# Kernel tuning notes

Hardware: AMD Instinct MI355X
Metric: run time of the kernel (lower is better)

Reference implementation:

```python
import math
import jax, jax.numpy as jnp
from jax import lax

D_MODEL = 1024
BATCH = 32
SEQ = 256
DEPTH = 2
DEC_BATCH = 2
DEC_SEQ = 2048
PAST_LEN = 512

GRID_W = 64
ROPE_THETA = 10000.0
NORM_EPS = 1e-6
Q_BLOCK = 128

D_MIX = D_MODEL
BRANCH = D_MIX // 4

HEAD_DIM = 64
GQA_HEADS = BRANCH // HEAD_DIM
GQA_KV_HEADS = GQA_HEADS // 2

GLA_HEADS = 4
GLA_DV = BRANCH // GLA_HEADS
GLA_DK = GLA_DV // 2
GLA_LR = 16
GLA_TAU = 16.0
GLA_CHUNK = 64

MLA_HEADS = 4
MLA_V = BRANCH // MLA_HEADS
MLA_NOPE = 64
MLA_ROPE = 32
MLA_Q_RANK = 3 * D_MODEL // 16
MLA_KV_RANK = D_MODEL // 8

SSD_HEADS = 4
SSD_HEAD_DIM = BRANCH // SSD_HEADS
SSD_GROUPS = 2
SSD_STATE = 64
SSD_CONV = 5
SSD_CHUNK = 64
SSD_CONV_CH = BRANCH + 2 * SSD_GROUPS * SSD_STATE

PROJ_SIZES = (
    GQA_HEADS * HEAD_DIM, GQA_KV_HEADS * HEAD_DIM, GQA_KV_HEADS * HEAD_DIM, BRANCH,
    GLA_HEADS * GLA_DK, GLA_HEADS * GLA_DK, GLA_HEADS * GLA_DV, 2 * GLA_LR, BRANCH,
    MLA_Q_RANK, MLA_KV_RANK, MLA_ROPE, BRANCH,
    BRANCH, SSD_CONV_CH, 2 * SSD_HEADS,
)
PROJ_SPLITS = tuple(sum(PROJ_SIZES[:i + 1]) for i in range(len(PROJ_SIZES) - 1))
PROJ_DIM = sum(PROJ_SIZES)


F32 = jnp.float32


def rms_norm(x, g):
    xf = x.astype(F32)
    y = xf * lax.rsqrt(jnp.mean(xf * xf, axis=-1, keepdims=True) + NORM_EPS)
    return (y * g.astype(F32)).astype(x.dtype)


def axial_rope_angles(n_tok, rot_dim):
    rows = n_tok // GRID_W
    row = jnp.repeat(jnp.arange(rows), GRID_W).astype(F32)
    col = jnp.tile(jnp.arange(GRID_W), rows).astype(F32)
    n_freq = rot_dim // 4
    inv = ROPE_THETA ** (-jnp.arange(n_freq, dtype=F32) / n_freq)
    ang = jnp.stack([row[:, None] * inv, col[:, None] * inv], axis=1)
    return jnp.cos(ang), jnp.sin(ang)


def apply_axial_rope(x, cos, sin):
    B, N, H, R = x.shape
    nf = R // 4
    xr = x.astype(F32).reshape(B, N, H, 2, 2, nf)
    x1, x2 = xr[..., 0, :], xr[..., 1, :]
    cs, sn = cos[None, :, None], sin[None, :, None]
    out = jnp.stack([x1 * cs - x2 * sn, x2 * cs + x1 * sn], axis=-2)
    return out.reshape(B, N, H, R).astype(x.dtype)


def block_attention(q, k, v, scale):
    B, Nq = q.shape[0], q.shape[1]
    nb = Nq // Q_BLOCK
    qb = q.reshape(B, nb, Q_BLOCK, *q.shape[2:]).swapaxes(0, 1)

    def one_block(qblk):
        s = jnp.einsum('bqhgd,bkhd->bhgqk', qblk, k, preferred_element_type=F32) * scale
        p = jax.nn.softmax(s, axis=-1)
        return jnp.einsum('bhgqk,bkhd->bqhgd', p.astype(v.dtype), v)

    o = lax.map(one_block, qb)
    return o.swapaxes(0, 1).reshape(B, Nq, q.shape[2], q.shape[3], v.shape[-1])


def centred_dwconv(x, w, b):
    out = lax.conv_general_dilated(
        x, w[:, None, :].astype(x.dtype), window_strides=(1,),
        padding=[(SSD_CONV // 2, SSD_CONV // 2)],
        dimension_numbers=('NWC', 'WIO', 'NWC'), feature_group_count=x.shape[-1])
    return out + b.astype(x.dtype)


def gla_chunked(q, k, v, logg, s0):
    B, N, H, dk = q.shape
    dv = v.shape[-1]
    C = GLA_CHUNK
    nc = N // C
    qc = q.astype(F32).reshape(B, nc, C, H, dk)
    kc = k.astype(F32).reshape(B, nc, C, H, dk)
    vc = v.astype(F32).reshape(B, nc, C, H, dv)
    b = jnp.cumsum(logg.astype(F32).reshape(B, nc, C, H, dk), axis=2)
    b_last = b[:, :, -1:]
    q_dec = qc * jnp.exp(b)
    k_in = kc * jnp.exp(-b)
    k_out = kc * jnp.exp(b_last - b)
    mask = jnp.tril(jnp.ones((C, C), bool))
    att = jnp.einsum('bnihd,bnjhd->bnhij', q_dec, k_in)
    att = jnp.where(mask, att, 0.0)
    o_intra = jnp.einsum('bnhij,bnjhe->bnihe', att, vc)
    chunk_upd = jnp.einsum('bnjhd,bnjhe->bnhde', k_out, vc)
    chunk_dec = jnp.exp(b_last[:, :, 0])

    def step(s, inp):
        qd, dec, upd = inp
        o = jnp.einsum('bihd,bhde->bihe', qd, s)
        return dec[..., None] * s + upd, o

    s_fin, o_inter = lax.scan(step, s0.astype(F32),
                              (q_dec.swapaxes(0, 1), chunk_dec.swapaxes(0, 1), chunk_upd.swapaxes(0, 1)))
    o = o_intra + o_inter.swapaxes(0, 1)
    return o.reshape(B, N, H, dv), s_fin


def ssd_chunked(x, dt, a, bm, cm, h0):
    B, N, H, P = x.shape
    G, S = bm.shape[2], bm.shape[3]
    R = H // G
    C = SSD_CHUNK
    nc = N // C
    xc = (x.astype(F32) * dt[..., None]).reshape(B, nc, C, G, R, P)
    cum = jnp.cumsum(a.reshape(B, nc, C, G, R), axis=2)
    bc = bm.astype(F32).reshape(B, nc, C, G, S)
    cc = cm.astype(F32).reshape(B, nc, C, G, S)
    causal = jnp.tril(jnp.ones((C, C), bool))[:, :, None, None]
    seg = cum[:, :, :, None] - cum[:, :, None, :]
    decay_ij = jnp.exp(jnp.where(causal, seg, -jnp.inf))
    scores = jnp.einsum('bnigs,bnjgs->bnijg', cc, bc)
    y_intra = jnp.einsum('bnijg,bnijgr,bnjgrp->bnigrp', scores, decay_ij, xc)
    decay_out = jnp.exp(cum[:, :, -1:] - cum)
    chunk_state = jnp.einsum('bnjgs,bnjgr,bnjgrp->bngrps', bc, decay_out, xc)
    chunk_decay = jnp.exp(cum[:, :, -1])

    def step(h, inp):
        c_n, cum_n, dec_n, st_n = inp
        y = jnp.einsum('bigs,bgrps->bigrp', c_n, h) * jnp.exp(cum_n)[..., None]
        return dec_n[..., None, None] * h + st_n, y

    h_fin, y_inter = lax.scan(step, h0.astype(F32).reshape(B, G, R, P, S),
                              (cc.swapaxes(0, 1), cum.swapaxes(0, 1), chunk_decay.swapaxes(0, 1), chunk_state.swapaxes(0, 1)))
    y = y_intra + y_inter.swapaxes(0, 1)
    return y.reshape(B, N, H, P), h_fin.reshape(B, H, P, S)


def flip(t):
    return jnp.flip(t, axis=1)


def trunk_layer(x, mod, p, cache):
    is_ctx = cache is None
    B, N, _ = x.shape
    dt_x = x.dtype
    shift, scale, gate = jnp.split(mod, 3, axis=-1)
    h = rms_norm(x, p['norm_pre']) * (1 + scale) + shift
    u = h @ p['w_in']
    (gq, gk, gv, ggate, lq, lk, lv, lglr, lgate, mcq, mckv, mkr, mgate, sz, sxbc, sdt) = jnp.split(u, PROJ_SPLITS, axis=-1)
    if not is_ctx:
        k_gqa_c, v_gqa_c, ckv_c, kr_c, s_gla_c, s_ssd_c = cache
        cos_h, sin_h = axial_rope_angles(N, HEAD_DIM)
        cos_r, sin_r = axial_rope_angles(N, MLA_ROPE)

    qa = rms_norm(gq.reshape(B, N, GQA_HEADS, HEAD_DIM), p['gqa_q_norm'])
    ka = rms_norm(gk.reshape(B, N, GQA_KV_HEADS, HEAD_DIM), p['gqa_k_norm'])
    va = gv.reshape(B, N, GQA_KV_HEADS, HEAD_DIM)
    if is_ctx:
        qa_use, ka_all, va_all = qa, ka, va
    else:
        qa_use = apply_axial_rope(qa, cos_h, sin_h)
        ka_all = jnp.concatenate([k_gqa_c.astype(dt_x), apply_axial_rope(ka, cos_h, sin_h)], axis=1)
        va_all = jnp.concatenate([v_gqa_c.astype(dt_x), va], axis=1)
    o_a = block_attention(qa_use.reshape(B, N, GQA_KV_HEADS, GQA_HEADS // GQA_KV_HEADS, HEAD_DIM),
                          ka_all, va_all, HEAD_DIM ** -0.5).reshape(B, N, BRANCH)
    o_a = o_a * jax.nn.silu(ggate)

    qb = lq.reshape(B, N, GLA_HEADS, GLA_DK) * (GLA_DK ** -0.5)
    kb = lk.reshape(B, N, GLA_HEADS, GLA_DK)
    vb = lv.reshape(B, N, GLA_HEADS, GLA_DV)
    glr = lglr.reshape(B, N, 2, GLA_LR).astype(F32)
    logg = jax.nn.log_sigmoid(jnp.einsum('bndr,dre->bnde', glr, p['gla_w_gate'].astype(F32))
                              + p['gla_b_gate'].astype(F32)) / GLA_TAU
    logg = logg.reshape(B, N, 2, GLA_HEADS, GLA_DK)
    s_gla0 = jnp.zeros((B, 2, GLA_HEADS, GLA_DK, GLA_DV), F32) if is_ctx else s_gla_c
    o_f, s_f = gla_chunked(qb, kb, vb, logg[:, :, 0], s_gla0[:, 0])
    o_bw, s_bw = gla_chunked(flip(qb), flip(kb), flip(vb), flip(logg[:, :, 1]), s_gla0[:, 1])
    o_gla = rms_norm(o_f + flip(o_bw), p['gla_norm']).reshape(B, N, BRANCH).astype(dt_x)
    o_b = o_gla * jax.nn.silu(lgate)

    cq = rms_norm(mcq, p['mla_q_norm'])
    qm = (cq @ p['mla_w_uq']).reshape(B, N, MLA_HEADS, MLA_NOPE + MLA_ROPE)
    q_nope, q_rope = qm[..., :MLA_NOPE], qm[..., MLA_NOPE:]
    ckv = rms_norm(mckv, p['mla_kv_norm'])
    if is_ctx:
        ckv_all, kr_all = ckv, mkr
    else:
        q_rope = apply_axial_rope(q_rope, cos_r, sin_r)
        kr_lat = apply_axial_rope(mkr[:, :, None, :], cos_r, sin_r)[:, :, 0]
        ckv_all = jnp.concatenate([ckv_c.astype(dt_x), ckv], axis=1)
        kr_all = jnp.concatenate([kr_c.astype(dt_x), kr_lat], axis=1)
    nk = ckv_all.shape[1]
    kvm = (ckv_all @ p['mla_w_ukv']).reshape(B, nk, MLA_HEADS, MLA_NOPE + MLA_V)
    k_nope, v_m = kvm[..., :MLA_NOPE], kvm[..., MLA_NOPE:]
    k_m = jnp.concatenate([k_nope, jnp.broadcast_to(kr_all[:, :, None, :], (B, nk, MLA_HEADS, MLA_ROPE))], axis=-1)
    q_m = jnp.concatenate([q_nope, q_rope], axis=-1)[:, :, :, None, :]
    o_c = block_attention(q_m, k_m, v_m, (MLA_NOPE + MLA_ROPE) ** -0.5).reshape(B, N, BRANCH)
    o_c = o_c * jax.nn.silu(mgate)

    xbc = jax.nn.silu(centred_dwconv(sxbc, p['ssd_conv_w'], p['ssd_conv_b']))
    xs, bs, cs = jnp.split(xbc, [BRANCH, BRANCH + SSD_GROUPS * SSD_STATE], axis=-1)
    xs = xs.reshape(B, N, SSD_HEADS, SSD_HEAD_DIM)
    bs = bs.reshape(B, N, SSD_GROUPS, SSD_STATE)
    cs = cs.reshape(B, N, SSD_GROUPS, SSD_STATE)
# ... rest of the reference not shown
```

## Files before the change

### kernel.hip

```cpp
#include <hip/hip_runtime.h>
#include <hip/hip_cooperative_groups.h>
#include <cstdio>
namespace cg = cooperative_groups;

typedef unsigned short u16;
using bf16x8 = __attribute__((ext_vector_type(8))) short;
using f32x4 = __attribute__((ext_vector_type(4))) float;
using u32x4 = __attribute__((ext_vector_type(4))) unsigned;
#define DI __device__ __forceinline__

static constexpr size_t WS_MOD = 0;
static constexpr size_t WS_BAR = 512ull << 10;
static constexpr size_t WS_WINT = 1ull << 20;
static constexpr size_t WS_WOUTT = WS_WINT + 2ull * 3072 * 1024 * 2;
static constexpr size_t WS_WUQT = WS_WOUTT + 2ull * 1024 * 1024 * 2;
static constexpr size_t WS_WUKVT = WS_WUQT + 2ull * 384 * 192 * 2;
static constexpr size_t WS_H = WS_WUKVT + 2ull * 512 * 128 * 2;
static constexpr size_t WS_U = WS_H + 12288ull * 1024 * 2;
static constexpr size_t WS_SIDE = WS_U + 12288ull * 3072 * 2;
static constexpr size_t WS_QG = WS_SIDE + 12288ull * 40 * 4;
static constexpr size_t WS_KG = WS_QG + 12288ull * 256 * 2;
static constexpr size_t WS_VGT = WS_KG + 13312ull * 128 * 2;
static constexpr size_t WS_QM = WS_VGT + 13312ull * 128 * 2;
static constexpr size_t WS_KM = WS_QM + 12288ull * 384 * 2;
// ... 246 lines not shown
        float4 g4 = ((const float4*)gate)[i * 64 + lane], n4 = ((const float4*)np)[i * 64 + lane];
        x[i].x += g4.x * (o[i].x * rr * n4.x); x[i].y += g4.y * (o[i].y * rr * n4.y);
        x[i].z += g4.z * (o[i].z * rr * n4.z); x[i].w += g4.w * (o[i].w * rr * n4.w);
        ntstore4(((float4*)(p.out + (size_t)row * 1024)) + i * 64 + lane, x[i]);
      }
    }
    if (l < 2) {
      float ss = 0;
#pragma unroll
      for (int i = 0; i < 4; ++i) ss += x[i].x * x[i].x + x[i].y * x[i].y + x[i].z * x[i].z + x[i].w * x[i].w;
      ss = wave_sum(ss);
      const float rr = rsqrtf(ss * (1.f / 1024.f) + EPS);
      const float* sh = MOD + (l * 3 + cond) * 3072; const float* sc = sh + 1024;
      const float* np = p.in[12] + l * 1024;
#pragma unroll
      for (int i = 0; i < 4; ++i) {
        float4 s4 = ((const float4*)sh)[i * 64 + lane], c4 = ((const float4*)sc)[i * 64 + lane], n4 = ((const float4*)np)[i * 64 + lane];
        st4bf(H + (size_t)row * 1024 + i * 256 + lane * 4,
              x[i].x * rr * n4.x * (1.f + c4.x) + s4.x, x[i].y * rr * n4.y * (1.f + c4.y) + s4.y,
              x[i].z * rr * n4.z * (1.f + c4.z) + s4.z, x[i].w * rr * n4.w * (1.f + c4.w) + s4.w);
      }
    }
  }
}

template <int MODE>
DI void gemm_tile(const u16* __restrict__ A, const u16* __restrict__ Bt, int mt, int nt, char* cout, float* side, char* smem) {
  u16* As = (u16*)smem;
  const int tid = otid(), lane = tid & 63, w = tid >> 6, r = lane & 15, g = lane >> 4;
  const int wm = w & 1, wn = w >> 1;
  constexpr int TI = MODE == 1 ? 3 : 4;
  constexpr int BMT = TI * 32, WMT = TI * 16;
  const u16* Ag = A + (size_t)(mt * BMT) * 1024;
  const u16* Bg = Bt + (size_t)(nt * 128) * 1024;
  f32x4 acc[4][TI];
#pragma unroll
  for (int i = 0; i < 4; ++i)
#pragma unroll
    for (int j = 0; j < TI; ++j) acc[i][j] = (f32x4){0.f, 0.f, 0.f, 0.f};
  u32x4 ra[2][TI], rb[2][4];
  float rrow[TI];
  if (MODE == 1) {
#pragma unroll
    for (int ti = 0; ti < TI; ++ti) { const float2 q = *(const float2*)(side + (size_t)(mt * BMT + wm * WMT + ti * 16 + r) * 2); rrow[ti] = rsqrtf((q.x + q.y) * (1.f / 256.f) + EPS); }
  }
  const int lrow = tid >> 3, lch = (tid & 7) * 8;
  const int lsw = ((tid & 7) ^ ((lrow >> 1) & 7)) * 8;
  const int rsw = (r >> 1) & 7;
#define G_LOAD(SET, KT) { _Pragma("unroll") for (int i = 0; i < 4; ++i) { if (i < TI) ra[SET][i < TI ? i : 0] = *(const u32x4*)(Ag + (size_t)(lrow + 32 * i) * 1024 + (KT) * 64 + lch); rb[SET][i] = *(const u32x4*)(Bg + (size_t)(lrow + 32 * i) * 1024 + (KT) * 64 + lch); } }
#define G_STORE(SET, BUFI) { u16* as_ = As + (BUFI) * (256 * 64); u16* bs_ = as_ + 128 * 64; _Pragma("unroll") for (int i = 0; i < 4; ++i) { if (i < TI) *(u32x4*)(as_ + (lrow + 32 * i) * 64 + lsw) = ra[SET][i < TI ? i : 0]; *(u32x4*)(bs_ + (lrow + 32 * i) * 64 + lsw) = rb[SET][i]; } }
#define G_COMPUTE(BUFI) { const u16* as_ = As + (BUFI) * (256 * 64); const u16* bs_ = as_ + 128 * 64; \
    _Pragma("unroll") for (int s = 0; s < 2; ++s) { bf16x8 wf[4], xf[TI]; const int co = ((s * 4 + g) ^ rsw) * 8; \
      _Pragma("unroll") for (int i = 0; i < 4; ++i) { wf[i] = ldfrag(bs_ + (wn * 64 + i * 16 + r) * 64 + co); if (i < TI) xf[i < TI ? i : 0] = ldfrag(as_ + (wm * WMT + i * 16 + r) * 64 + co); } \
      _Pragma("unroll") for (int ni = 0; ni < 4; ++ni) _Pragma("unroll") for (int ti = 0; ti < TI; ++ti) acc[ni][ti] = mfma(wf[ni], xf[ti], acc[ni][ti]); } }
  G_LOAD(0, 0)
  G_LOAD(1, 1)
  G_STORE(0, 0)
  __syncthreads();
  for (int kt = 0; kt < 16; kt += 2) {
    if (MODE == 1 && kt == 12) {
#pragma unroll
      for (int ni = 0; ni < 4; ++ni)
#pragma unroll
        for (int ti = 0; ti < TI; ++ti) acc[ni][ti] = acc[ni][ti] * (1.f / rrow[ti]);
    }
    if (kt + 2 < 16) G_LOAD(0, kt + 2)
    G_COMPUTE(0)
    G_STORE(1, 1)
    __syncthreads();
    if (kt + 3 < 16) G_LOAD(1, kt + 3)
    G_COMPUTE(1)
    if (kt + 2 < 16) G_STORE(0, 0)
    __syncthreads();
  }
#undef G_LOAD
#undef G_STORE
#undef G_COMPUTE
  u16* Cs = (u16*)smem;
#pragma unroll
  for (int ni = 0; ni < 4; ++ni)
#pragma unroll
    for (int ti = 0; ti < TI; ++ti) {
      f32x4 v = acc[ni][ti];
      if (MODE == 0) {
        const int tok = mt * BMT + wm * WMT + ti * 16 + r;
        const int n = nt * 128 + wn * 64 + ni * 16 + g * 4;
        if (n >= 1280 && n < 1312) *(float4*)(side + (size_t)tok * 40 + (n - 1280)) = make_float4(v[0], v[1], v[2], v[3]);
        if (n >= 2944 && n < 2952) *(float4*)(side + (size_t)tok * 40 + 32 + (n - 2944)) = make_float4(v[0], v[1], v[2], v[3]);
      } else {
        v = v * rrow[ti];
      }
      st4bf(Cs + (wm * WMT + ti * 16 + r) * 136 + wn * 64 + ni * 16 + g * 4, v[0], v[1], v[2], v[3]);
    }
  __syncthreads();
  {
    constexpr int LDC = MODE == 0 ? 3072 : 1024;
    u16* outp = (u16*)cout + (size_t)(mt * BMT) * LDC + nt * 128;
#pragma unroll
    for (int i = 0; i < TI * 2; ++i) {
      const int idx = tid + 256 * i, row = idx >> 4, chk = idx & 15;
      *(u32x4*)(outp + (size_t)row * LDC + chk * 8) = *(const u32x4*)(Cs + row * 136 + chk * 8);
    }
  }
  __syncthreads();
}

DI void vt_store_tile(const u16* tile, u16* vt_base, int nk, int key0) {
// ... 581 lines not shown
DI void d_attn(const P& p, int kind, int seqtok0, int kvoff, int nk, int h, int qt, char* smem) {
  const u16* U = (const u16*)(p.ws + WS_U); u16* Ocat = (u16*)(p.ws + WS_H);
  const int tokb = seqtok0 + qt * 128;
  if (kind == 0) {
    const u16* Qg = (const u16*)(p.ws + WS_QG); const u16* Kg = (const u16*)(p.ws + WS_KG); const u16* VgT = (const u16*)(p.ws + WS_VGT);
    attn_block<2>(Qg + h * 64, 256, Kg + (size_t)kvoff * 128 + (h >> 1) * 64, 128, VgT + (size_t)kvoff * 128 + (size_t)(h >> 1) * 64 * nk, nk, U + 512 + h * 64, Ocat + h * 64, tokb, smem);
  } else {
    const u16* Qm = (const u16*)(p.ws + WS_QM); const u16* Km = (const u16*)(p.ws + WS_KM); const u16* VmT = (const u16*)(p.ws + WS_VMT);
    attn_block<3>(Qm + h * 96, 384, Km + (size_t)kvoff * 384 + h * 96, 384, VmT + (size_t)kvoff * 256 + (size_t)h * 64 * nk, nk, U + 1920 + h * 64, Ocat + 512 + h * 64, tokb, smem);
  }
}

DI void d_gla(const P& p, int l, int tt, int h, char* smem) {
  const TI ti = tile_info(tt);
  const int t0 = ti.t0;
  float* CB = (float*)smem; float* TT = CB + 4096;
  u16* ATT = (u16*)smem;
  u16* Qd = (u16*)(TT + 64);
  u16* Kin = Qd + 2 * 64 * 40;
  u16* VT = Kin + 2 * 64 * 40;
  u16* ST = VT + 64 * 72;
  const u16* U = (const u16*)(p.ws + WS_U);
  const int tid = otid();
  {
    const float* src = (const float*)(p.ws + WS_CBG) + (size_t)(tt * 4 + h) * 4160;
#pragma unroll
    for (int i = 0; i < 4; ++i) *(float4*)(CB + (tid + 256 * i) * 4) = *(const float4*)(src + (tid + 256 * i) * 4);
    if (tid < 16) *(float4*)(TT + tid * 4) = *(const float4*)(src + 4096 + tid * 4);
  }
  __syncthreads();
  {
    const int tok = tid >> 2, sub = tid & 3;
    float q[8], k[8];
    ld8bf(U + (size_t)(t0 + tok) * 3072 + 768 + h * 32 + sub * 8, q);
    ld8bf(U + (size_t)(t0 + tok) * 3072 + 896 + h * 32 + sub * 8, k);
#pragma unroll
    for (int dir = 0; dir < 2; ++dir) {
      float qd[8], ki[8];
#pragma unroll
      for (int e = 0; e < 8; ++e) { const float cb = CB[(dir * 64 + tok) * 32 + sub * 8 + e]; qd[e] = q[e] * 0.17677669529f * __expf(cb); ki[e] = k[e] * __expf(-cb); }
      st4bf(Qd + (dir * 64 + tok) * 40 + sub * 8, qd[0], qd[1], qd[2], qd[3]); st4bf(Qd + (dir * 64 + tok) * 40 + sub * 8 + 4, qd[4], qd[5], qd[6], qd[7]);
      st4bf(Kin + (dir * 64 + tok) * 40 + sub * 8, ki[0], ki[1], ki[2], ki[3]); st4bf(Kin + (dir * 64 + tok) * 40 + sub * 8 + 4, ki[4], ki[5], ki[6], ki[7]);
    }
    const u16* vs = U + (size_t)(t0 + tok) * 3072 + 1024 + h * 64 + sub * 16;
    u32x4 v0 = *(const u32x4*)vs, v1 = *(const u32x4*)(vs + 8);
#pragma unroll
    for (int e = 0; e < 4; ++e) {
      VT[(sub * 16 + e * 2) * 72 + tok] = (u16)(v0[e] & 0xffffu); VT[(sub * 16 + e * 2 + 1) * 72 + tok] = (u16)(v0[e] >> 16);
      VT[(sub * 16 + 8 + e * 2) * 72 + tok] = (u16)(v1[e] & 0xffffu); VT[(sub * 16 + 8 + e * 2 + 1) * 72 + tok] = (u16)(v1[e] >> 16);
    }
  }
  {
    const int d = tid >> 3, e0 = (tid & 7) * 8;
    const float* GUPD = (const float*)(p.ws + WS_GUPD); const float* GDEC = (const float*)(p.ws + WS_GDEC);
#pragma unroll
    for (int dir = 0; dir < 2; ++dir) {
      float S[8];
      if (!ti.isctx) {
        const float* up = GUPD + (size_t)((tt * 2 + dir) * 4 + h) * 2048 + tid * 8;
        const float4 a = *(const float4*)up, b4 = *(const float4*)(up + 4);
        S[0] = a.x; S[1] = a.y; S[2] = a.z; S[3] = a.w; S[4] = b4.x; S[5] = b4.y; S[6] = b4.z; S[7] = b4.w;
      } else {
        const int npred = dir == 0 ? ti.c : 3 - ti.c;
        float4 ua[4], ub[4]; float dc[4];
#pragma unroll
        for (int q = 0; q < 4; ++q) {
          if (q <= npred) {
            const int cc = dir == 0 ? q : 3 - q;
            const int chunk = tt - ti.c + cc;
            dc[q] = GDEC[((chunk * 2 + dir) * 4 + h) * 32 + d];
            const float* up = GUPD + (size_t)((chunk * 2 + dir) * 4 + h) * 2048 + tid * 8;
            ua[q] = *(const float4*)up; ub[q] = *(const float4*)(up + 4);
          }
        }
#pragma unroll
        for (int e = 0; e < 8; ++e) S[e] = 0.f;
#pragma unroll
        for (int q = 0; q < 3; ++q) {
          if (q < npred) {
            S[0] = dc[q] * S[0] + ua[q].x; S[1] = dc[q] * S[1] + ua[q].y; S[2] = dc[q] * S[2] + ua[q].z; S[3] = dc[q] * S[3] + ua[q].w;
            S[4] = dc[q] * S[4] + ub[q].x; S[5] = dc[q] * S[5] + ub[q].y; S[6] = dc[q] * S[6] + ub[q].z; S[7] = dc[q] * S[7] + ub[q].w;
          }
        }
        if (npred == 3) {
          float* o = p.out + OUT_SG + (size_t)(((ti.b * 2 + l) * 2 + dir) * 4 + h) * 2048 + tid * 8;
          *(float4*)o = make_float4(dc[3] * S[0] + ua[3].x, dc[3] * S[1] + ua[3].y, dc[3] * S[2] + ua[3].z, dc[3] * S[3] + ua[3].w);
          *(float4*)(o + 4) = make_float4(dc[3] * S[4] + ub[3].x, dc[3] * S[5] + ub[3].y, dc[3] * S[6] + ub[3].z, dc[3] * S[7] + ub[3].w);
        }
      }
#pragma unroll
      for (int e = 0; e < 8; ++e) ST[(dir * 64 + e0 + e) * 40 + d] = f2bf(S[e]);
    }
  }
  __syncthreads();
  const int lane = tid & 63, w = tid >> 6, r = lane & 15, g = lane >> 4;
  f32x4 o[4];
#pragma unroll
  for (int e = 0; e < 4; ++e) o[e] = (f32x4){0.f, 0.f, 0.f, 0.f};
  for (int dir = 0; dir < 2; ++dir) {
    const bf16x8 bq = ldfrag(Qd + (dir * 64 + w * 16 + r) * 40 + g * 8);
    const int itok = w * 16 + r;
#pragma unroll
    for (int jt = 0; jt < 4; ++jt) {
      f32x4 s = mfma(ldfrag(Kin + (dir * 64 + jt * 16 + r) * 40 + g * 8), bq, (f32x4){0.f, 0.f, 0.f, 0.f});
      float v[4];
#pragma unroll
      for (int i = 0; i < 4; ++i) { const int j = jt * 16 + g * 4 + i; const bool keep = dir == 0 ? (j <= itok) : (j >= itok); v[i] = keep ? s[i] : 0.f; }
      st4bf(ATT + itok * 72 + jt * 16 + g * 4, v[0], v[1], v[2], v[3]);
    }
    __syncthreads();
#pragma unroll
    for (int s = 0; s < 2; ++s) {
      const bf16x8 bt = ldfrag(ATT + (w * 16 + r) * 72 + s * 32 + g * 8);
#pragma unroll
      for (int et = 0; et < 4; ++et) o[et] = mfma(ldfrag(VT + (et * 16 + r) * 72 + s * 32 + g * 8), bt, o[et]);
    }
#pragma unroll
    for (int et = 0; et < 4; ++et) o[et] = mfma(ldfrag(ST + (dir * 64 + et * 16 + r) * 40 + g * 8), bq, o[et]);
    __syncthreads();
  }
  float ss = 0;
#pragma unroll
  for (int et = 0; et < 4; ++et) ss += o[et][0] * o[et][0] + o[et][1] * o[et][1] + o[et][2] * o[et][2] + o[et][3] * o[et][3];
  ss = xsum16(ss); ss = xsum32(ss);
  const float rr = rsqrtf(ss * (1.f / 64.f) + EPS);
  const int t = t0 + w * 16 + r;
  u16* Ocat = (u16*)(p.ws + WS_H);
#pragma unroll
  for (int et = 0; et < 4; ++et) {
    const int e = et * 16 + g * 4;
    float gt[4]; ld4bf(U + (size_t)t * 3072 + 1312 + h * 64 + e, gt);
    const float4 gn = *(const float4*)(p.in[20] + l * 64 + e);
    st4bf(Ocat + (size_t)t * 1024 + 256 + h * 64 + e, o[et][0] * rr * gn.x * silu(gt[0]), o[et][1] * rr * gn.y * silu(gt[1]), o[et][2] * rr * gn.z * silu(gt[2]), o[et][3] * rr * gn.w * silu(gt[3]));
  }
  __syncthreads();
}

DI void d_ssd(const P& p, int l, int tt, int grp, char* smem) {
  const TI ti = tile_info(tt);
  const int t0 = ti.t0;
  u16* XsT = (u16*)smem;
  u16* Bm = XsT + 128 * 72;
// ... 28 lines not shown
      if (lane == 63) TOT[cb8] = v;
    }
  }
  float ss = 0;
  const int itok = w * 16 + r;
  const int t = t0 + itok;
  {
    f32x4 y[2][4];
#pragma unroll
    for (int a = 0; a < 2; ++a)
#pragma unroll
      for (int b = 0; b < 4; ++b) y[a][b] = (f32x4){0.f, 0.f, 0.f, 0.f};
    __syncthreads();
    {
      const int tok = tid >> 2, sub = tid & 3;
      const u16* xs = XBC + (size_t)(t0 + tok) * 512 + grp * 128 + sub * 32;
#pragma unroll
      for (int q = 0; q < 4; ++q) {
        u32x4 v = *(const u32x4*)(xs + q * 8);
#pragma unroll
        for (int e = 0; e < 4; ++e) { XsT[(sub * 32 + q * 8 + e * 2) * 72 + tok] = (u16)(v[e] & 0xffffu); XsT[(sub * 32 + q * 8 + e * 2 + 1) * 72 + tok] = (u16)(v[e] >> 16); }
      }
      const u16* bs = XBC + (size_t)(t0 + tok) * 512 + 256 + grp * 64 + sub * 16;
      *(u32x4*)(Bm + tok * 72 + sub * 16) = *(const u32x4*)bs; *(u32x4*)(Bm + tok * 72 + sub * 16 + 8) = *(const u32x4*)(bs + 8);
      const u16* cs = XBC + (size_t)(t0 + tok) * 512 + 384 + grp * 64 + sub * 16;
      *(u32x4*)(Cm + tok * 72 + sub * 16) = *(const u32x4*)cs; *(u32x4*)(Cm + tok * 72 + sub * 16 + 8) = *(const u32x4*)(cs + 8);
    }
    __syncthreads();
    f32x4 sc[4];
    const bf16x8 c0 = ldfrag(Cm + (w * 16 + r) * 72 + g * 8), c1 = ldfrag(Cm + (w * 16 + r) * 72 + 32 + g * 8);
#pragma unroll
    for (int jt = 0; jt < 4; ++jt) {
      sc[jt] = mfma(ldfrag(Bm + (jt * 16 + r) * 72 + g * 8), c0, (f32x4){0.f, 0.f, 0.f, 0.f});
      sc[jt] = mfma(ldfrag(Bm + (jt * 16 + r) * 72 + 32 + g * 8), c1, sc[jt]);
    }
#pragma unroll
    for (int hd = 0; hd < 2; ++hd) {
      const int head = grp * 2 + hd;
      for (int dir = 0; dir < 2; ++dir) {
        const int cb8 = dir * 4 + head;
        const float ci = CUM[cb8 * 64 + itok];
#pragma unroll
        for (int jt = 0; jt < 4; ++jt) {
          float v[4];
#pragma unroll
          for (int i = 0; i < 4; ++i) {
            const int j = jt * 16 + g * 4 + i; const bool keep = dir == 0 ? (j <= itok) : (j >= itok);
            v[i] = keep ? sc[jt][i] * __expf(ci - CUM[cb8 * 64 + j]) * DT[cb8 * 64 + j] : 0.f;
          }
          st4bf(M + itok * 72 + jt * 16 + g * 4, v[0], v[1], v[2], v[3]);
        }
        {
          const int pp = tid >> 2, s0 = (tid & 3) * 16;
          const float* SDEC = (const float*)(p.ws + WS_SDEC);
          for (int hf = 0; hf < 2; ++hf) {
            float hs[8];
            if (!ti.isctx) {
              const float* st = SST + (size_t)((tt * 2 + dir) * 4 + head) * 4096 + tid * 16 + hf * 8;
              const float4 a = ((const float4*)st)[0], b4 = ((const float4*)st)[1];
              hs[0] = a.x; hs[1] = a.y; hs[2] = a.z; hs[3] = a.w; hs[4] = b4.x; hs[5] = b4.y; hs[6] = b4.z; hs[7] = b4.w;
            } else {
              const int npred = dir == 0 ? ti.c : 3 - ti.c;
              float4 ua[4], ub[4]; float dc[4];
#pragma unroll
              for (int q = 0; q < 4; ++q) {
                if (q <= npred) {
                  const int cc = dir == 0 ? q : 3 - q;
                  const int chunk = tt - ti.c + cc;
                  dc[q] = SDEC[(chunk * 2 + dir) * 4 + head];
                  const float* st = SST + (size_t)((chunk * 2 + dir) * 4 + head) * 4096 + tid * 16 + hf * 8;
                  ua[q] = ((const float4*)st)[0]; ub[q] = ((const float4*)st)[1];
                }
              }
#pragma unroll
              for (int e = 0; e < 8; ++e) hs[e] = 0.f;
#pragma unroll
              for (int q = 0; q < 3; ++q) {
                if (q < npred) {
                  hs[0] = dc[q] * hs[0] + ua[q].x; hs[1] = dc[q] * hs[1] + ua[q].y; hs[2] = dc[q] * hs[2] + ua[q].z; hs[3] = dc[q] * hs[3] + ua[q].w;
                  hs[4] = dc[q] * hs[4] + ub[q].x; hs[5] = dc[q] * hs[5] + ub[q].y; hs[6] = dc[q] * hs[6] + ub[q].z; hs[7] = dc[q] * hs[7] + ub[q].w;
                }
              }
              if (npred == 3) {
                float* o = p.out + OUT_SS + (size_t)(((ti.b * 2 + l) * 2 + dir) * 4 + head) * 4096 + tid * 16 + hf * 8;
                ((float4*)o)[0] = make_float4(dc[3] * hs[0] + ua[3].x, dc[3] * hs[1] + ua[3].y, dc[3] * hs[2] + ua[3].z, dc[3] * hs[3] + ua[3].w);
                ((float4*)o)[1] = make_float4(dc[3] * hs[4] + ub[3].x, dc[3] * hs[5] + ub[3].y, dc[3] * hs[6] + ub[3].z, dc[3] * hs[7] + ub[3].w);
              }
            }
            st4bf(Hst + pp * 72 + s0 + hf * 8, hs[0], hs[1], hs[2], hs[3]); st4bf(Hst + pp * 72 + s0 + hf * 8 + 4, hs[4], hs[5], hs[6], hs[7]);
          }
        }
        __syncthreads();
        const float ei = __expf(ci);
        const bf16x8 m0 = ldfrag(M + (w * 16 + r) * 72 + g * 8), m1 = ldfrag(M + (w * 16 + r) * 72 + 32 + g * 8);
#pragma unroll
        for (int pt = 0; pt < 4; ++pt) {
          y[hd][pt] = mfma(ldfrag(XsT + (hd * 64 + pt * 16 + r) * 72 + g * 8), m0, y[hd][pt]);
          y[hd][pt] = mfma(ldfrag(XsT + (hd * 64 + pt * 16 + r) * 72 + 32 + g * 8), m1, y[hd][pt]);
          f32x4 tmp = mfma(ldfrag(Hst + (pt * 16 + r) * 72 + g * 8), c0, (f32x4){0.f, 0.f, 0.f, 0.f});
          tmp = mfma(ldfrag(Hst + (pt * 16 + r) * 72 + 32 + g * 8), c1, tmp);
          y[hd][pt] = y[hd][pt] + tmp * ei;
        }
        __syncthreads();
      }
      const float dsk = p.in[29][l * 4 + head];
#pragma unroll
      for (int pt = 0; pt < 4; ++pt) {
        float z[4]; ld4bf(U + (size_t)t * 3072 + 2176 + head * 64 + pt * 16 + g * 4, z);
        float v[4];
#pragma unroll
        for (int i = 0; i < 4; ++i) {
          v[i] = (y[hd][pt][i] + dsk * bf2f(XsT[(hd * 64 + pt * 16 + g * 4 + i) * 72 + itok])) * silu(z[i]);
          ss += v[i] * v[i];
        }
        const int c = head * 64 + pt * 16 + g * 4;
        const float4 gn = *(const float4*)(p.in[30] + l * 256 + c);
        st4bf((u16*)(p.ws + WS_H) + (size_t)t * 1024 + 768 + c, v[0] * gn.x, v[1] * gn.y, v[2] * gn.z, v[3] * gn.w);
      }
    }
  }
  ss = xsum16(ss); ss = xsum32(ss);
  if (g == 0) ((float*)(p.ws + WS_SSQ))[t * 2 + grp] = ss;
  __syncthreads();
}


DI void scan_latent_item(const P& p, int l, int L) {
  float* GUPD = (float*)(p.ws + WS_GUPD); const float* GDEC = (const float*)(p.ws + WS_GDEC);
  float* SST = (float*)(p.ws + WS_SST); const float* SDEC = (const float*)(p.ws + WS_SDEC);
  const int e = L % 1536; const int rest = L / 1536; const int head = rest & 3, dir = (rest >> 2) & 1, b = rest >> 3;
  const int tt0 = 128 + b * 32;
  const bool gla = e < 512;
  const int e4 = gla ? e * 4 : (e - 512) * 4;
  const int esz = gla ? 2048 : 4096;
  float* base = gla ? GUPD : SST;
  float4 S = *(const float4*)((gla ? p.in[7] : p.in[8]) + (size_t)(((b * 2 + l) * 2 + dir) * 4 + head) * esz + e4);
  for (int q0 = 0; q0 < 32; q0 += 16) {
    float4 u[16]; float dec[16];
    const int c0 = dir == 0 ? q0 : 31 - q0, cs = dir == 0 ? 1 : -1;
    float* upb = base + (size_t)(((tt0 + c0) * 2 + dir) * 4 + head) * esz + e4;
    const ptrdiff_t ust = (ptrdiff_t)cs * 8 * esz;
    const float* dcb = gla ? GDEC + (((tt0 + c0) * 2 + dir) * 4 + head) * 32 + (e4 >> 6) : SDEC + ((tt0 + c0) * 2 + dir) * 4 + head;
    const int dst = cs * (gla ? 256 : 8);
#pragma unroll
    for (int k = 0; k < 16; ++k) { u[k] = *(const float4*)(upb + k * ust); dec[k] = dcb[k * dst]; }
#pragma unroll
    for (int k = 0; k < 16; ++k) {
      *(float4*)(upb + k * ust) = S;
      S.x = dec[k] * S.x + u[k].x; S.y = dec[k] * S.y + u[k].y; S.z = dec[k] * S.z + u[k].z; S.w = dec[k] * S.w + u[k].w;
    }
  }
}

DI void phaseB(const P& p, int l, char* smem) {
  const int xcd = blockIdx.x & 7, slot = blockIdx.x >> 3, nslot = gridDim.x >> 3;
  for (int i = slot; i < 288; i += nslot) {
    const int ntb = i / 96, rem = i % 96;
    gemm_tile<0>((const u16*)(p.ws + WS_H), (const u16*)(p.ws + WS_WINT) + (size_t)l * 3072 * 1024, xcd * 12 + (rem >> 3), ntb * 8 + (rem & 7), p.ws + WS_U, (float*)(p.ws + WS_SIDE), smem);
  }
}
DI void phaseE(const P& p, int l, char* smem) {
  const int xcd = blockIdx.x & 7, slot = blockIdx.x >> 3, nslot = gridDim.x >> 3;
  for (int i = slot; i < 128; i += nslot)
    gemm_tile<1>((const u16*)(p.ws + WS_H), (const u16*)(p.ws + WS_WOUTT) + (size_t)l * 1024 * 1024, xcd * 16 + (i >> 3), i & 7, p.ws + WS_U, (float*)(p.ws + WS_SSQ), smem);
}
DI void phaseC(const P& p, int l, char* smem) {
  for (int job = blockIdx.x; job < 1744; job += gridDim.x) {
    if (job < 384) c_ssd(p, l, job >> 1, job & 1, smem);
    else if (job >= 400 && job < 416) c_cache(p, l, job - 400, smem);
    else if (job < 1360) { const int idx = job < 400 ? job - 384 : job - 400; if (idx < 768) c_gla(p, l, idx >> 2, idx & 3, smem); else c_gqa(p, l, idx - 768, smem); }
    else { const int idx = job - 1360; if (idx < 192) c_mla_q(p, l, idx, smem); else c_mla_kv(p, l, idx - 192, smem); }
  }
}
DI void d_light(const P& p, int l, int j, char* smem) {
  if (j < 384) d_ssd(p, l, j >> 1, j & 1, smem);
  else if (j < 1152) { const int q = j - 384; d_gla(p, l, q >> 2, q & 3, smem); }
  else {
    const int q = j - 1152; const int kind = q >> 8, rem = q & 255; const int seq = rem >> 3, h = (rem >> 1) & 3, qt = rem & 1;
    d_attn(p, kind, seq * 256, seq * 256, 256, h, qt, smem);
  }
}
#define XB_SDONE(i) (XCD_BAR_WORDS + 64 * (i))
#define BAR_TOTAL_WORDS (XCD_BAR_WORDS + 64 * 4)
DI void phaseD(const P& p, int l, char* smem, const XcdBarrier& xb) {
  const int bid = blockIdx.x, G = gridDim.x, tid0 = otid();
  unsigned* sdone = (unsigned*)(p.ws + WS_BAR) + XB_SDONE(l);
  bool scan_ready = false;
  if (G == 512) {
    if (bid >= 416) {
      scan_latent_item(p, l, (bid - 416) * 256 + tid0);
      asm volatile("s_waitcnt vmcnt(0)" ::: "memory");
      __syncthreads();
      if (tid0 == 0) {
        __builtin_amdgcn_fence(__ATOMIC_RELEASE, "agent");
        asm volatile("s_waitcnt vmcnt(0)" ::: "memory");
        (void)xb_add(sdone, 1u);
      }
    }
  } else {
    for (int L = bid * 256 + tid0; L < 24576; L += G * 256) scan_latent_item(p, l, L);
    xcd_barrier(xb);
    scan_ready = true;
  }
  for (int step = 0;; ++step) {
    int heavy = -1, light = -1;
    if (G == 512) {
      if (step > 4) break;
      if (bid < 256) { if (step == 0) heavy = bid; else if (step == 1) light = 1152 + bid; else if (step == 2) light = 896 + bid; }
      else {
        const int nb = bid - 256;
        if (nb < 128) { if (step < 4) light = step * 128 + nb; }
        else if (step < 3) light = 384 + step * 128 + nb;
        else light = 1408 + (nb - 128) * 2 + (step - 3);
      }
    } else {
      const int job = bid + step * G;
      if (job >= 256 + 1664) break;
      if (job < 256) heavy = job; else light = job - 256;
    }
    if (heavy >= 0) {
      const int combo = (heavy & 7) * 2 + (heavy >> 7), qt = (heavy >> 3) & 15;
      const int kind = combo >> 3, b = (combo >> 2) & 1, h = combo & 3;
      d_attn(p, kind, 8192 + b * 2048, 8192 + b * 2560, 2560, h, qt, smem);
    } else if (light >= 0) {
      const bool latent_tile = light < 384 ? (light >> 1) >= 128 : (light < 1152 ? ((light - 384) >> 2) >= 128 : false);
      if (latent_tile && !scan_ready) {
        if (tid0 == 0) {
          unsigned sp = 0;
          while (xb_ld(sdone) < 96u) { __builtin_amdgcn_s_sleep(1); if (++sp > (1u << 22)) break; }
          __builtin_amdgcn_fence(__ATOMIC_ACQUIRE, "agent");
          asm volatile("s_waitcnt vmcnt(0)" ::: "memory");
        }
        __syncthreads();
        scan_ready = true;
      }
      d_light(p, l, light, smem);
    }
  }
}

__global__ void __launch_bounds__(256, 2) mega(P p) {
  __shared__ __attribute__((aligned(16))) char smem[SMEM_BYTES];
  __shared__ uint4 xb_words;
  if (threadIdx.x == 0) xb_words = make_uint4(0u, 0u, 0u, 0u);
  __syncthreads();
  const XcdBarrier xb = xcd_barrier_post((unsigned*)(p.ws + WS_BAR), (volatile LAS unsigned*)&xb_words);
  if (p.out == nullptr) cg::this_grid().sync();
  phase0(p, smem);
  xcd_barrier(xb);
  for (int l = 0; l < 2; ++l) {
    phaseA(p, l); xcd_barrier(xb);
    phaseB(p, l, smem); xcd_barrier(xb);
    phaseC(p, l, smem); xcd_barrier(xb);
    phaseD(p, l, smem, xb); xcd_barrier(xb);
    phaseE(p, l, smem); xcd_barrier(xb);
  }
  phaseA(p, 2);
}

extern "C" void kernel_launch(void* const* d_in, const int* in_sizes, int n_in, void* d_out, int out_size, void* d_ws, size_t ws_size, hipStream_t stream) {
  static int grid_blocks = 0;
  if (!grid_blocks) {
    int dev = 0, cus = 0, per_cu = 0;
    hipGetDevice(&dev);
    hipDeviceGetAttribute(&cus, hipDeviceAttributeMultiprocessorCount, dev);
    hipOccupancyMaxActiveBlocksPerMultiprocessor(&per_cu, mega, 256, 0);
    if (per_cu > 2) per_cu = 2;
    if (per_cu < 1) per_cu = 1;
    grid_blocks = cus * per_cu;
  }
  P p{};
  for (int i = 0; i < 31; ++i) p.in[i] = (const float*)d_in[i];
  p.out = (float*)d_out;
  p.ws = (char*)d_ws;
  hipMemsetAsync((char*)d_ws + WS_BAR, 0, BAR_TOTAL_WORDS * sizeof(unsigned), stream);
  void* args[] = {&p};
  hipError_t e = hipLaunchCooperativeKernel((void*)mega, dim3(grid_blocks), dim3(256), args, 0, stream);
  if (e != hipSuccess) fprintf(stderr, "cooperative launch failed: %s (grid %d)\n", hipGetErrorString(e), grid_blocks);
}
#ifdef SPLIT_TEST
__global__ void __launch_bounds__(256, 2) k_p0(P p) { __shared__ __attribute__((aligned(16))) char smem[SMEM_BYTES]; phase0(p, smem); }
__global__ void __launch_bounds__(256, 2) k_a(P p, int l) { phaseA(p, l); }
__global__ void __launch_bounds__(256, 2) k_b(P p, int l) { __shared__ __attribute__((aligned(16))) char smem[SMEM_BYTES]; phaseB(p, l, smem); }
__global__ void __launch_bounds__(256, 2) k_e(P p, int l) { __shared__ __attribute__((aligned(16))) char smem[SMEM_BYTES]; phaseE(p, l, smem); }
__global__ void __launch_bounds__(256, 2) k_cmla(P p, int l) { __shared__ __attribute__((aligned(16))) char smem[SMEM_BYTES]; c_mla_q(p, l, blockIdx.x, smem); c_mla_kv(p, l, blockIdx.x, smem); }
__global__ void __launch_bounds__(256, 2) k_ccache(P p, int l) { __shared__ __attribute__((aligned(16))) char smem[SMEM_BYTES]; c_cache(p, l, blockIdx.x, smem); }
__global__ void __launch_bounds__(256, 2) k_cssd(P p, int l) { __shared__ __attribute__((aligned(16))) char smem[SMEM_BYTES]; c_ssd(p, l, blockIdx.x, blockIdx.y, smem); }
__global__ void __launch_bounds__(256, 2) k_cgqa(P p, int l) { __shared__ __attribute__((aligned(16))) char smem[SMEM_BYTES]; c_gqa(p, l, blockIdx.x, smem); }
__global__ void __launch_bounds__(256, 2) k_cgla(P p, int l) { __shared__ __attribute__((aligned(16))) char smem[SMEM_BYTES]; c_gla(p, l, blockIdx.x, blockIdx.y, smem); }
__global__ void __launch_bounds__(256, 2) k_dattn(P p, int l) { __shared__ __attribute__((aligned(16))) char smem[SMEM_BYTES]; d_attn(p, blockIdx.y, 0, 0, 256 + 256 * l, blockIdx.x & 3, blockIdx.x >> 2, smem); }
__global__ void __launch_bounds__(256, 2) k_dgla(P p, int l) { __shared__ __attribute__((aligned(16))) char smem[SMEM_BYTES]; d_gla(p, l, blockIdx.x, blockIdx.y, smem); }
__global__ void __launch_bounds__(256, 2) k_dssd(P p, int l) { __shared__ __attribute__((aligned(16))) char smem[SMEM_BYTES]; d_ssd(p, l, blockIdx.x, blockIdx.y, smem); }
#endif
```

Measured before the change: 804.7 us.

## Move GLA/SSD state scans into a dedicated grid phase and raise MFMA priority

The chunk-state prefix scans for both context and latent sequences now run in a separate grid-wide phase before the attention phase. Before, each context tile recomputed its own short prefix recurrence inline, and the latent scan overlapped with phase D through spare blocks and a flag-based wait. Tiles now just read precomputed states, which removes redundant recurrence work and the spin-wait logic. The cost is an extra grid barrier and the loss of overlap between the latent scan and the heavy attention work. Separately, s_setprio is raised around the MFMA burst in the GEMM inner loop.

```diff
diff --git a/kernel.hip b/kernel.hip
--- a/kernel.hip
+++ b/kernel.hip
@@ -322,7 +322,9 @@
 #define G_COMPUTE(BUFI) { const u16* as_ = As + (BUFI) * (256 * 64); const u16* bs_ = as_ + 128 * 64; \
     _Pragma("unroll") for (int s = 0; s < 2; ++s) { bf16x8 wf[4], xf[TI]; const int co = ((s * 4 + g) ^ rsw) * 8; \
       _Pragma("unroll") for (int i = 0; i < 4; ++i) { wf[i] = ldfrag(bs_ + (wn * 64 + i * 16 + r) * 64 + co); if (i < TI) xf[i < TI ? i : 0] = ldfrag(as_ + (wm * WMT + i * 16 + r) * 64 + co); } \
-      _Pragma("unroll") for (int ni = 0; ni < 4; ++ni) _Pragma("unroll") for (int ti = 0; ti < TI; ++ti) acc[ni][ti] = mfma(wf[ni], xf[ti], acc[ni][ti]); } }
+      __builtin_amdgcn_s_setprio(1); \
+      _Pragma("unroll") for (int ni = 0; ni < 4; ++ni) _Pragma("unroll") for (int ti = 0; ti < TI; ++ti) acc[ni][ti] = mfma(wf[ni], xf[ti], acc[ni][ti]); \
+      __builtin_amdgcn_s_setprio(0); } }
   G_LOAD(0, 0)
   G_LOAD(1, 1)
   G_STORE(0, 0)
@@ -1010,42 +1012,12 @@
   }
   {
     const int d = tid >> 3, e0 = (tid & 7) * 8;
-    const float* GUPD = (const float*)(p.ws + WS_GUPD); const float* GDEC = (const float*)(p.ws + WS_GDEC);
+    const float* GUPD = (const float*)(p.ws + WS_GUPD);
 #pragma unroll
     for (int dir = 0; dir < 2; ++dir) {
-      float S[8];
-      if (!ti.isctx) {
-        const float* up = GUPD + (size_t)((tt * 2 + dir) * 4 + h) * 2048 + tid * 8;
-        const float4 a = *(const float4*)up, b4 = *(const float4*)(up + 4);
-        S[0] = a.x; S[1] = a.y; S[2] = a.z; S[3] = a.w; S[4] = b4.x; S[5] = b4.y; S[6] = b4.z; S[7] = b4.w;
-      } else {
-        const int npred = dir == 0 ? ti.c : 3 - ti.c;
-        float4 ua[4], ub[4]; float dc[4];
-#pragma unroll
-        for (int q = 0; q < 4; ++q) {
-          if (q <= npred) {
-            const int cc = dir == 0 ? q : 3 - q;
-            const int chunk = tt - ti.c + cc;
-            dc[q] = GDEC[((chunk * 2 + dir) * 4 + h) * 32 + d];
-            const float* up = GUPD + (size_t)((chunk * 2 + dir) * 4 + h) * 2048 + tid * 8;
-            ua[q] = *(const float4*)up; ub[q] = *(const float4*)(up + 4);
-          }
-        }
-#pragma unroll
-        for (int e = 0; e < 8; ++e) S[e] = 0.f;
-#pragma unroll
-        for (int q = 0; q < 3; ++q) {
-          if (q < npred) {
-            S[0] = dc[q] * S[0] + ua[q].x; S[1] = dc[q] * S[1] + ua[q].y; S[2] = dc[q] * S[2] + ua[q].z; S[3] = dc[q] * S[3] + ua[q].w;
-            S[4] = dc[q] * S[4] + ub[q].x; S[5] = dc[q] * S[5] + ub[q].y; S[6] = dc[q] * S[6] + ub[q].z; S[7] = dc[q] * S[7] + ub[q].w;
-          }
-        }
-        if (npred == 3) {
-          float* o = p.out + OUT_SG + (size_t)(((ti.b * 2 + l) * 2 + dir) * 4 + h) * 2048 + tid * 8;
-          *(float4*)o = make_float4(dc[3] * S[0] + ua[3].x, dc[3] * S[1] + ua[3].y, dc[3] * S[2] + ua[3].z, dc[3] * S[3] + ua[3].w);
-          *(float4*)(o + 4) = make_float4(dc[3] * S[4] + ub[3].x, dc[3] * S[5] + ub[3].y, dc[3] * S[6] + ub[3].z, dc[3] * S[7] + ub[3].w);
-        }
-      }
+      const float* up = GUPD + (size_t)((tt * 2 + dir) * 4 + h) * 2048 + tid * 8;
+      const float4 a = *(const float4*)up, b4 = *(const float4*)(up + 4);
+      const float S[8] = {a.x, a.y, a.z, a.w, b4.x, b4.y, b4.z, b4.w};
 #pragma unroll
       for (int e = 0; e < 8; ++e) ST[(dir * 64 + e0 + e) * 40 + d] = f2bf(S[e]);
     }
@@ -1180,43 +1152,10 @@
         }
         {
           const int pp = tid >> 2, s0 = (tid & 3) * 16;
-          const float* SDEC = (const float*)(p.ws + WS_SDEC);
-          for (int hf = 0; hf < 2; ++hf) {
-            float hs[8];
-            if (!ti.isctx) {
-              const float* st = SST + (size_t)((tt * 2 + dir) * 4 + head) * 4096 + tid * 16 + hf * 8;
-              const float4 a = ((const float4*)st)[0], b4 = ((const float4*)st)[1];
-              hs[0] = a.x; hs[1] = a.y; hs[2] = a.z; hs[3] = a.w; hs[4] = b4.x; hs[5] = b4.y; hs[6] = b4.z; hs[7] = b4.w;
-            } else {
-              const int npred = dir == 0 ? ti.c : 3 - ti.c;
-              float4 ua[4], ub[4]; float dc[4];
-#pragma unroll
-              for (int q = 0; q < 4; ++q) {
-                if (q <= npred) {
-                  const int cc = dir == 0 ? q : 3 - q;
-                  const int chunk = tt - ti.c + cc;
-                  dc[q] = SDEC[(chunk * 2 + dir) * 4 + head];
-                  const float* st = SST + (size_t)((chunk * 2 + dir) * 4 + head) * 4096 + tid * 16 + hf * 8;
-                  ua[q] = ((const float4*)st)[0]; ub[q] = ((const float4*)st)[1];
-                }
-              }
-#pragma unroll
-              for (int e = 0; e < 8; ++e) hs[e] = 0.f;
-#pragma unroll
-              for (int q = 0; q < 3; ++q) {
-                if (q < npred) {
-                  hs[0] = dc[q] * hs[0] + ua[q].x; hs[1] = dc[q] * hs[1] + ua[q].y; hs[2] = dc[q] * hs[2] + ua[q].z; hs[3] = dc[q] * hs[3] + ua[q].w;
-                  hs[4] = dc[q] * hs[4] + ub[q].x; hs[5] = dc[q] * hs[5] + ub[q].y; hs[6] = dc[q] * hs[6] + ub[q].z; hs[7] = dc[q] * hs[7] + ub[q].w;
-                }
-              }
-              if (npred == 3) {
-                float* o = p.out + OUT_SS + (size_t)(((ti.b * 2 + l) * 2 + dir) * 4 + head) * 4096 + tid * 16 + hf * 8;
-                ((float4*)o)[0] = make_float4(dc[3] * hs[0] + ua[3].x, dc[3] * hs[1] + ua[3].y, dc[3] * hs[2] + ua[3].z, dc[3] * hs[3] + ua[3].w);
-                ((float4*)o)[1] = make_float4(dc[3] * hs[4] + ub[3].x, dc[3] * hs[5] + ub[3].y, dc[3] * hs[6] + ub[3].z, dc[3] * hs[7] + ub[3].w);
-              }
-            }
-            st4bf(Hst + pp * 72 + s0 + hf * 8, hs[0], hs[1], hs[2], hs[3]); st4bf(Hst + pp * 72 + s0 + hf * 8 + 4, hs[4], hs[5], hs[6], hs[7]);
-          }
+          const float* st = SST + (size_t)((tt * 2 + dir) * 4 + head) * 4096 + tid * 16;
+          const float4 h0 = ((const float4*)st)[0], h1 = ((const float4*)st)[1], h2 = ((const float4*)st)[2], h3 = ((const float4*)st)[3];
+          st4bf(Hst + pp * 72 + s0, h0.x, h0.y, h0.z, h0.w); st4bf(Hst + pp * 72 + s0 + 4, h1.x, h1.y, h1.z, h1.w);
+          st4bf(Hst + pp * 72 + s0 + 8, h2.x, h2.y, h2.z, h2.w); st4bf(Hst + pp * 72 + s0 + 12, h3.x, h3.y, h3.z, h3.w);
         }
         __syncthreads();
         const float ei = __expf(ci);
@@ -1253,30 +1192,38 @@
 }
 
 
-DI void scan_latent_item(const P& p, int l, int L) {
+DI void phaseS(const P& p, int l) {
+  const int tid = otid();
   float* GUPD = (float*)(p.ws + WS_GUPD); const float* GDEC = (const float*)(p.ws + WS_GDEC);
   float* SST = (float*)(p.ws + WS_SST); const float* SDEC = (const float*)(p.ws + WS_SDEC);
-  const int e = L % 1536; const int rest = L / 1536; const int head = rest & 3, dir = (rest >> 2) & 1, b = rest >> 3;
-  const int tt0 = 128 + b * 32;
-  const bool gla = e < 512;
-  const int e4 = gla ? e * 4 : (e - 512) * 4;
-  const int esz = gla ? 2048 : 4096;
-  float* base = gla ? GUPD : SST;
-  float4 S = *(const float4*)((gla ? p.in[7] : p.in[8]) + (size_t)(((b * 2 + l) * 2 + dir) * 4 + head) * esz + e4);
-  for (int q0 = 0; q0 < 32; q0 += 16) {
-    float4 u[16]; float dec[16];
-    const int c0 = dir == 0 ? q0 : 31 - q0, cs = dir == 0 ? 1 : -1;
-    float* upb = base + (size_t)(((tt0 + c0) * 2 + dir) * 4 + head) * esz + e4;
-    const ptrdiff_t ust = (ptrdiff_t)cs * 8 * esz;
-    const float* dcb = gla ? GDEC + (((tt0 + c0) * 2 + dir) * 4 + head) * 32 + (e4 >> 6) : SDEC + ((tt0 + c0) * 2 + dir) * 4 + head;
-    const int dst = cs * (gla ? 256 : 8);
-#pragma unroll
-    for (int k = 0; k < 16; ++k) { u[k] = *(const float4*)(upb + k * ust); dec[k] = dcb[k * dst]; }
-#pragma unroll
-    for (int k = 0; k < 16; ++k) {
-      *(float4*)(upb + k * ust) = S;
-      S.x = dec[k] * S.x + u[k].x; S.y = dec[k] * S.y + u[k].y; S.z = dec[k] * S.z + u[k].z; S.w = dec[k] * S.w + u[k].w;
-    }
+  const int total = 34 * 8 * 1536;
+  for (int idx = blockIdx.x * 256 + tid; idx < total; idx += gridDim.x * 256) {
+    const int e = idx % 1536; const int rest = idx / 1536; const int head = rest & 3, dir = (rest >> 2) & 1, seq = rest >> 3;
+    int nc, tt0, isctx, b;
+    if (seq < 32) { nc = 4; tt0 = seq * 4; isctx = 1; b = seq; } else { nc = 32; tt0 = 128 + (seq - 32) * 32; isctx = 0; b = seq - 32; }
+    const bool gla = e < 512;
+    const int e4 = gla ? e * 4 : (e - 512) * 4;
+    const int esz = gla ? 2048 : 4096;
+    float* base = gla ? GUPD : SST;
+    const float* s0p = (gla ? p.in[7] : p.in[8]) + (size_t)(((b * 2 + l) * 2 + dir) * 4 + head) * esz + e4;
+    float4 S = isctx ? make_float4(0.f, 0.f, 0.f, 0.f) : *(const float4*)s0p;
+    for (int q0 = 0; q0 < nc; q0 += 4) {
+      float4 u[4]; float dec[4]; float4* up[4];
+#pragma unroll
+      for (int k = 0; k < 4; ++k) {
+        const int cc = dir == 0 ? q0 + k : nc - 1 - (q0 + k);
+        const int chunk = tt0 + cc;
+        up[k] = (float4*)(base + (size_t)((chunk * 2 + dir) * 4 + head) * esz + e4);
+        u[k] = *up[k];
+        dec[k] = gla ? GDEC[((chunk * 2 + dir) * 4 + head) * 32 + (e4 >> 6)] : SDEC[(chunk * 2 + dir) * 4 + head];
+      }
+#pragma unroll
+      for (int k = 0; k < 4; ++k) {
+        *up[k] = S;
+        S.x = dec[k] * S.x + u[k].x; S.y = dec[k] * S.y + u[k].y; S.z = dec[k] * S.z + u[k].z; S.w = dec[k] * S.w + u[k].w;
+      }
+    }
+    if (isctx) *(float4*)(p.out + (gla ? OUT_SG : OUT_SS) + (size_t)(((b * 2 + l) * 2 + dir) * 4 + head) * esz + e4) = S;
   }
 }
 
@@ -1308,28 +1255,8 @@
     d_attn(p, kind, seq * 256, seq * 256, 256, h, qt, smem);
   }
 }
-#define XB_SDONE(i) (XCD_BAR_WORDS + 64 * (i))
-#define BAR_TOTAL_WORDS (XCD_BAR_WORDS + 64 * 4)
-DI void phaseD(const P& p, int l, char* smem, const XcdBarrier& xb) {
-  const int bid = blockIdx.x, G = gridDim.x, tid0 = otid();
-  unsigned* sdone = (unsigned*)(p.ws + WS_BAR) + XB_SDONE(l);
-  bool scan_ready = false;
-  if (G == 512) {
-    if (bid >= 416) {
-      scan_latent_item(p, l, (bid - 416) * 256 + tid0);
-      asm volatile("s_waitcnt vmcnt(0)" ::: "memory");
-      __syncthreads();
-      if (tid0 == 0) {
-        __builtin_amdgcn_fence(__ATOMIC_RELEASE, "agent");
-        asm volatile("s_waitcnt vmcnt(0)" ::: "memory");
-        (void)xb_add(sdone, 1u);
-      }
-    }
-  } else {
-    for (int L = bid * 256 + tid0; L < 24576; L += G * 256) scan_latent_item(p, l, L);
-    xcd_barrier(xb);
-    scan_ready = true;
-  }
+DI void phaseD(const P& p, int l, char* smem) {
+  const int bid = blockIdx.x, G = gridDim.x;
   for (int step = 0;; ++step) {
     int heavy = -1, light = -1;
     if (G == 512) {
@@ -1350,20 +1277,7 @@
       const int combo = (heavy & 7) * 2 + (heavy >> 7), qt = (heavy >> 3) & 15;
       const int kind = combo >> 3, b = (combo >> 2) & 1, h = combo & 3;
       d_attn(p, kind, 8192 + b * 2048, 8192 + b * 2560, 2560, h, qt, smem);
-    } else if (light >= 0) {
-      const bool latent_tile = light < 384 ? (light >> 1) >= 128 : (light < 1152 ? ((light - 384) >> 2) >= 128 : false);
-      if (latent_tile && !scan_ready) {
-        if (tid0 == 0) {
-          unsigned sp = 0;
-          while (xb_ld(sdone) < 96u) { __builtin_amdgcn_s_sleep(1); if (++sp > (1u << 22)) break; }
-          __builtin_amdgcn_fence(__ATOMIC_ACQUIRE, "agent");
-          asm volatile("s_waitcnt vmcnt(0)" ::: "memory");
-        }
-        __syncthreads();
-        scan_ready = true;
-      }
-      d_light(p, l, light, smem);
-    }
+    } else if (light >= 0) d_light(p, l, light, smem);
   }
 }
 
@@ -1380,7 +1294,8 @@
     phaseA(p, l); xcd_barrier(xb);
     phaseB(p, l, smem); xcd_barrier(xb);
     phaseC(p, l, smem); xcd_barrier(xb);
-    phaseD(p, l, smem, xb); xcd_barrier(xb);
+    phaseS(p, l); xcd_barrier(xb);
+    phaseD(p, l, smem); xcd_barrier(xb);
     phaseE(p, l, smem); xcd_barrier(xb);
   }
   phaseA(p, 2);
@@ -1401,7 +1316,7 @@
   for (int i = 0; i < 31; ++i) p.in[i] = (const float*)d_in[i];
   p.out = (float*)d_out;
   p.ws = (char*)d_ws;
-  hipMemsetAsync((char*)d_ws + WS_BAR, 0, BAR_TOTAL_WORDS * sizeof(unsigned), stream);
+  hipMemsetAsync((char*)d_ws + WS_BAR, 0, XCD_BAR_WORDS * sizeof(unsigned), stream);
   void* args[] = {&p};
   hipError_t e = hipLaunchCooperativeKernel((void*)mega, dim3(grid_blocks), dim3(256), args, 0, stream);
   if (e != hipSuccess) fprintf(stderr, "cooperative launch failed: %s (grid %d)\n", hipGetErrorString(e), grid_blocks);
```

Result: no change. 796.7 us (-1.0%).
